# Kernel optimization log

Hardware: AMD Instinct MI355X
Metric: run time of the kernel (lower is better)

## Reference

```python
"""Hybrid streaming-encoder residual block (1 layer): parallel gated token mixers.

x (BATCH, SEQ, D_MODEL) float32 -> y (BATCH, SEQ, D_MODEL).
Each layer: h = RMSNorm(x); one combined input projection h @ w_in gives
  mixer A columns: q, k, v, SiLU gate  (chunked attention, 8 heads x 64, relative bias)
  mixer B columns: u, v, SiLU gate     (gMLP spatial gating, 4 groups x 128 ch, 128-pos chunks)
  branch gates: 2 x D_MODEL sigmoid logits.
Each branch output is multiplied by SiLU(its gate path), projected to D_MODEL, the
two projected branches are merged with per-channel sigmoid gates, then one output
projection and a residual add. A final RMSNorm closes the trunk.
"""
import jax, jax.numpy as jnp
from jax import lax
import numpy as np

D_MODEL = 1024
BATCH = 8
SEQ = 4096
DEPTH = 1

CHUNK = 64
EPS = 1e-6
N_HEADS_A = 8
HEAD_DIM_A = 64
D_A = N_HEADS_A * HEAD_DIM_A
N_PREV_CHUNKS = 8
BAND = (N_PREV_CHUNKS + 1) * CHUNK
REL_CLIP = 128
N_REL = 2 * REL_CLIP + 1
SGU_CHUNK = 128
N_GROUPS_B = 4
GROUP_DIM_B = 128
D_B = N_GROUPS_B * GROUP_DIM_B
SPLITS = (D_A, D_A, D_A, D_A, D_B, D_B, D_B, D_MODEL, D_MODEL)
D_IN = sum(SPLITS)
NEG_INF = -1e30


def rmsnorm(x, g):
    xf = x.astype(jnp.float32)
    y = xf * lax.rsqrt(jnp.mean(xf * xf, axis=-1, keepdims=True) + EPS)
    return (y * g.astype(jnp.float32)).astype(x.dtype)


def layernorm(x, g, b):
    xf = x.astype(jnp.float32)
    mu = jnp.mean(xf, axis=-1, keepdims=True)
    var = jnp.mean(jnp.square(xf - mu), axis=-1, keepdims=True)
    y = (xf - mu) * lax.rsqrt(var + EPS)
    return (y * g.astype(jnp.float32) + b.astype(jnp.float32)).astype(x.dtype)


def chunked_rel_attention(q, k, v, rel_bias):
    b, s, _ = q.shape
    nc = s // CHUNK
    qc = q.reshape(b, nc, CHUNK, N_HEADS_A, HEAD_DIM_A)

    def band(t):
        t = t.reshape(b, nc, CHUNK, N_HEADS_A, HEAD_DIM_A)
        tp = jnp.pad(t, ((0, 0), (N_PREV_CHUNKS, 0), (0, 0), (0, 0), (0, 0)))
        return jnp.concatenate([tp[:, j:j + nc] for j in range(N_PREV_CHUNKS + 1)], axis=2)

    kb, vb = band(k), band(v)
    q_off = jnp.arange(CHUNK)
    k_off = jnp.arange(BAND) - N_PREV_CHUNKS * CHUNK
    dist = q_off[:, None] - k_off[None, :]
    bias = rel_bias[:, jnp.clip(dist, -REL_CLIP, REL_CLIP) + REL_CLIP].astype(jnp.float32)
    key_chunk = jnp.arange(nc)[:, None] + k_off[None, :] // CHUNK
    valid = key_chunk >= 0
    scale = HEAD_DIM_A ** -0.5
    scores = jnp.einsum('bnqhd,bnkhd->bhnqk', qc, kb).astype(jnp.float32) * scale
    scores = scores + bias[None, :, None, :, :]
    scores = jnp.where(valid[None, None, :, None, :], scores, NEG_INF)
    p = jax.nn.softmax(scores, axis=-1).astype(v.dtype)
    out = jnp.einsum('bhnqk,bnkhd->bnqhd', p, vb)
    return out.reshape(b, s, D_A)


def spatial_gating(u, v, ln_g, ln_b, w_s, b_s):
    b, s, _ = v.shape
    nb = s // SGU_CHUNK
    vn = layernorm(v, ln_g, ln_b).reshape(b, nb, SGU_CHUNK, N_GROUPS_B, GROUP_DIM_B)
    tri = jnp.tril(jnp.ones((SGU_CHUNK, SGU_CHUNK), dtype=bool))
    w = jnp.where(tri[None], w_s, jnp.zeros_like(w_s))
    mixed = jnp.einsum('gts,bnsgc->bntgc', w, vn) + jnp.transpose(b_s)[:, :, None]
    return u * mixed.reshape(b, s, D_B)


def hybrid_layer(x, norm_g, w_in, b_gate, rel_bias, sgu_ln_g, sgu_ln_b, w_s, b_s, w_pa, w_pb, w_out):
    h = rmsnorm(x, norm_g)
    z = jnp.einsum('bsd,de->bse', h, w_in)
    idx = list(np.cumsum(SPLITS)[:-1])
    q, k, v, g_a, u_b, v_b, g_b, gate_a, gate_b = jnp.split(z, idx, axis=-1)
    y_a = chunked_rel_attention(q, k, v, rel_bias) * jax.nn.silu(g_a)
    y_b = spatial_gating(jax.nn.gelu(u_b), jax.nn.gelu(v_b), sgu_ln_g, sgu_ln_b, w_s, b_s) * jax.nn.silu(g_b)
    p_a = jnp.einsum('bse,ed->bsd', y_a, w_pa)
    p_b = jnp.einsum('bse,ed->bsd', y_b, w_pb)
    ga = jax.nn.sigmoid(gate_a + b_gate[:D_MODEL])
    gb = jax.nn.sigmoid(gate_b + b_gate[D_MODEL:])
    merged = ga * p_a + gb * p_b
    return x + jnp.einsum('bsd,de->bse', merged, w_out)


def setup_inputs(seed: int = 0) -> dict:
    key = jax.random.key(seed)
    ks = jax.random.split(key, 16)
    f32 = jnp.float32
    nrm = lambda k, shape, s: jax.random.normal(k, shape, f32) * s
    return {
        'x': jax.random.normal(ks[0], (BATCH, SEQ, D_MODEL), f32),
        'norm_g': 1.0 + nrm(ks[1], (DEPTH, D_MODEL), 0.05),
        'w_in': nrm(ks[2], (DEPTH, D_MODEL, D_IN), D_MODEL ** -0.5),
        'b_gate': nrm(ks[3], (DEPTH, 2 * D_MODEL), 0.1),
        'rel_bias': nrm(ks[4], (DEPTH, N_HEADS_A, N_REL), 0.5),
        'sgu_ln_g': 1.0 + nrm(ks[5], (DEPTH, D_B), 0.05),
        'sgu_ln_b': nrm(ks[6], (DEPTH, D_B), 0.05),
        'w_s': nrm(ks[7], (DEPTH, N_GROUPS_B, SGU_CHUNK, SGU_CHUNK), SGU_CHUNK ** -0.5),
        'b_s': 1.0 + nrm(ks[8], (DEPTH, N_GROUPS_B, SGU_CHUNK), 0.1),
        'w_pa': nrm(ks[9], (DEPTH, D_A, D_MODEL), D_A ** -0.5),
        'w_pb': nrm(ks[10], (DEPTH, D_B, D_MODEL), D_B ** -0.5),
        'w_out': nrm(ks[11], (DEPTH, D_MODEL, D_MODEL), D_MODEL ** -0.5),
        'final_g': 1.0 + nrm(ks[12], (D_MODEL,), 0.05),
    }


def reference(x, norm_g, w_in, b_gate, rel_bias, sgu_ln_g, sgu_ln_b, w_s, b_s, w_pa, w_pb, w_out, final_g):
    for l in range(DEPTH):
        x = hybrid_layer(x, norm_g[l], w_in[l], b_gate[l], rel_bias[l], sgu_ln_g[l], sgu_ln_b[l],
                         w_s[l], b_s[l], w_pa[l], w_pb[l], w_out[l])
    return rmsnorm(x, final_g)
```

## Files before the change

### kernel.hip

```cpp
#include <hip/hip_runtime.h>
#include <hip/hip_cooperative_groups.h>
#include <cstdio>
#include <cstdint>
namespace cg = cooperative_groups;
constexpr int NWAVES = 8;
constexpr int BATCH = 8, SEQ = 4096, D = 1024, M = BATCH * SEQ;
constexpr int DA = 512, DB = 512, DIN = 5632, NH = 8, HD = 64, NREL = 257;
constexpr float EPS = 1e-6f;
constexpr size_t MiB = 1u << 20;
constexpr size_t WS_RSTD = 1 * MiB;
constexpr size_t WS_WSB = 1 * MiB + 512 * 1024;
constexpr size_t WS_ROWSS = 2 * MiB;
constexpr size_t WS_WIN = 4 * MiB;
constexpr size_t WS_WP = 16 * MiB;
constexpr size_t WS_WO = 18 * MiB;
constexpr size_t WS_XB = 32 * MiB;
constexpr size_t WS_UB = 96 * MiB, WS_VB = 128 * MiB, WS_GB = 160 * MiB;
constexpr size_t WS_GTA = 192 * MiB, WS_GTB = 256 * MiB;
constexpr size_t WS_Y = 320 * MiB;
constexpr size_t WS_MRG = 384 * MiB;
constexpr size_t WS_END = 448 * MiB;
constexpr size_t DO_Q = 0, DO_K = 32 * MiB, DO_VT = 64 * MiB, DO_GA = 96 * MiB;

namespace pg8 {
#define PG8_LAS __attribute__((address_space(3)))
typedef unsigned short bf16_t;
typedef short bf16x8 __attribute__((ext_vector_type(8)));
typedef float f32x4 __attribute__((ext_vector_type(4)));
typedef unsigned u32x4 __attribute__((ext_vector_type(4)));
constexpr int BM = 256, BK = 64, HALF = 128, HTB = HALF * BK * 2  , STAGE_BYTES = 8 * HTB, NXCD = 8, WGM = 8;

__host__ __device__ __forceinline__ int lds_byte(int r, int c) { const int st = (r >> 4) * 2 + (c >> 5), rr = r & 15, cc = c & 31, ob = rr * 64 + cc * 2; return st * 1024 + (ob ^ (((ob >> 9) & 1) << 5)); }
__host__ __device__ __forceinline__ void stage_rc(int b, int& R, int& C) { const int st = b / 1024, sb = b % 1024, swz = sb ^ (((sb >> 9) & 1) << 5); R = (st >> 1) * 16 + swz / 64; C = (st & 1) * 32 + (swz % 64) / 2; }
__host__ __device__ __forceinline__ int perm32(int rho) { const int n = rho >> 4, i = rho & 15; return 8 * (i >> 2) + 4 * n + (i & 3); }

struct Unit { int pm, pn, kh; };
struct Gemm { const bf16_t* A; const bf16_t* Bt; int M, N, K, nt; size_t khstep; };

struct StaticOrder {
    int nM, nN, nwg, G, c;
    __host__ __device__ void init(int M, int N, int G_, int c_) { nM = M / BM; nN = N / BM; nwg = nM * nN; G = G_; c = c_; }
    __host__ __device__ bool next(int i, Unit& u) const {
        const long L = (long)i * G + c; if (L >= nwg) return false;
        int wgid = (int)L; { const int q = nwg / NXCD, r = nwg % NXCD, xcd = wgid % NXCD, off = wgid / NXCD; wgid = (xcd < r ? xcd * (q + 1) : r * (q + 1) + (xcd - r) * q) + off; }
        const int nig = WGM * nN, gid = wgid / nig, fm = gid * WGM, gsz = (nM - fm) < WGM ? (nM - fm) : WGM;
        u.pm = fm + ((wgid % nig) % gsz); u.pn = (wgid % nig) / gsz; u.kh = 0; return true;
    }
    __device__ __forceinline__ void a_ready(const Unit&) const {}
    __device__ __forceinline__ void done(const Unit&) const {}
};
struct SplitKOrder { StaticOrder B;
    __device__ bool next(int i, Unit& u) const { if (!B.next(i >> 1, u)) return false; u.kh = i & 1; return true; }
    __device__ __forceinline__ void a_ready(const Unit&) const {}
    __device__ __forceinline__ void done(const Unit&) const {}
};
typedef float f32x2_cv __attribute__((ext_vector_type(2))); typedef __bf16 bf16x2_cv __attribute__((ext_vector_type(2)));
__device__ __forceinline__ unsigned cvt_pk_bf16(float lo, float hi) { const f32x2_cv v = {lo, hi}; const bf16x2_cv b = __builtin_convertvector(v, bf16x2_cv); return __builtin_bit_cast(unsigned, b); }
typedef float f32x2 __attribute__((ext_vector_type(2)));

constexpr float LOG2E = 1.4426950408889634f;
constexpr float QSCALE = 0.125f * LOG2E;
__device__ __forceinline__ float sigm(float t) { return __builtin_amdgcn_rcpf(1.0f + __builtin_amdgcn_exp2f(-LOG2E * t)); }
__device__ __forceinline__ float bf_lo(unsigned w) { return __uint_as_float(w << 16); }
__device__ __forceinline__ float bf_hi(unsigned w) { return __uint_as_float(w & 0xffff0000u); }

struct EpiIn {
    static constexpr bool PERM = true, AFTER_DRAIN = false, MID = false;
    const float* rstd; const float* b_gate;
    unsigned char* ws; unsigned char* dout;
    __device__ __forceinline__ void operator()(const f32x4 (&acc)[2][2][4][2], const Unit& u, int wr, int wc, int fr, int fq) const {
        const int pn = u.pn, row0 = u.pm * BM + wr * 64 + fr, lc = wc * 32 + 8 * fq;
        if (pn < 4) {
            bf16_t* base = (bf16_t*)(dout + (pn < 2 ? DO_Q : DO_K)); const float sc = pn < 2 ? QSCALE : 1.0f; const int col0 = (pn & 1) * 256 + lc;
#pragma unroll
            for (int ai = 0; ai < 2; ++ai)
#pragma unroll
                for (int m = 0; m < 4; ++m) { bf16_t* rowp = base + (size_t)(row0 + ai * HALF + m * 16) * 512 + col0; const float s = rstd[row0 + ai * HALF + m * 16] * sc;
#pragma unroll
                    for (int bj = 0; bj < 2; ++bj) { const f32x4 v0 = acc[ai][bj][m][0] * s, v1 = acc[ai][bj][m][1] * s;
                        u32x4 w; w.x = cvt_pk_bf16(v0[0], v0[1]); w.y = cvt_pk_bf16(v0[2], v0[3]); w.z = cvt_pk_bf16(v1[0], v1[1]); w.w = cvt_pk_bf16(v1[2], v1[3]);
                        *(u32x4*)(rowp + bj * HALF) = w; } }
        } else if (pn < 6) {
#pragma unroll
            for (int ai = 0; ai < 2; ++ai)
#pragma unroll
                for (int m = 0; m < 4; ++m) { const int row = row0 + ai * HALF + m * 16, b = row >> 12, t = row & 4095; const float s = rstd[row0 + ai * HALF + m * 16];
#pragma unroll
                    for (int bj = 0; bj < 2; ++bj) { const int c0 = (pn - 4) * 256 + bj * HALF + lc;
                        bf16_t* p = (bf16_t*)(dout + DO_VT) + (((size_t)(b * 512 + c0)) << 12) + t;
#pragma unroll
                        for (int n = 0; n < 2; ++n)
#pragma unroll
                            for (int i = 0; i < 4; i += 2) { const unsigned w = cvt_pk_bf16(acc[ai][bj][m][n][i] * s, acc[ai][bj][m][n][i + 1] * s);
                                p[(size_t)(4 * n + i) << 12] = (bf16_t)(w & 0xffffu); p[(size_t)(4 * n + i + 1) << 12] = (bf16_t)(w >> 16); } } }
        } else if (pn < 14) {
            const int seg = (pn - 6) >> 1; bf16_t* base = (bf16_t*)(seg == 0 ? dout + DO_GA : ws + WS_UB + (size_t)(seg - 1) * (WS_VB - WS_UB));
            const bool gl = (seg == 1 || seg == 2); const float a1 = gl ? 1.5957691216057308f : 1.0f, a3 = gl ? 1.5957691216057308f * 0.044715f : 0.0f;
            const int col0 = (pn & 1) * 256 + lc;
#pragma unroll
            for (int ai = 0; ai < 2; ++ai)
#pragma unroll
                for (int m = 0; m < 4; ++m) { bf16_t* rowp = base + (size_t)(row0 + ai * HALF + m * 16) * 512 + col0; const float s = rstd[row0 + ai * HALF + m * 16];
#pragma unroll
                    for (int bj = 0; bj < 2; ++bj) { float o[8];
#pragma unroll
                        for (int n = 0; n < 2; ++n)
#pragma unroll
                            for (int i = 0; i < 4; ++i) { const float v = acc[ai][bj][m][n][i] * s; o[4 * n + i] = v * sigm(v * (a1 + a3 * v * v)); }
                        u32x4 w; w.x = cvt_pk_bf16(o[0], o[1]); w.y = cvt_pk_bf16(o[2], o[3]); w.z = cvt_pk_bf16(o[4], o[5]); w.w = cvt_pk_bf16(o[6], o[7]);
                        *(u32x4*)(rowp + bj * HALF) = w; } }
        } else {
            bf16_t* base = (bf16_t*)(ws + (pn < 18 ? WS_GTA : WS_GTB)); const int col0 = ((pn - 14) & 3) * 256 + lc, bcol0 = (pn - 14) * 256 + lc;
#pragma unroll
            for (int ai = 0; ai < 2; ++ai)
#pragma unroll
                for (int m = 0; m < 4; ++m) { bf16_t* rowp = base + (size_t)(row0 + ai * HALF + m * 16) * 1024 + col0; const float s = rstd[row0 + ai * HALF + m * 16];
#pragma unroll
                    for (int bj = 0; bj < 2; ++bj) { float o[8];
#pragma unroll
                        for (int n = 0; n < 2; ++n) { const f32x4 bvv = *(const f32x4*)(b_gate + bcol0 + bj * HALF + 4 * n);
#pragma unroll
                            for (int i = 0; i < 4; ++i) o[4 * n + i] = sigm(acc[ai][bj][m][n][i] * s + bvv[i]); }
                        u32x4 w; w.x = cvt_pk_bf16(o[0], o[1]); w.y = cvt_pk_bf16(o[2], o[3]); w.z = cvt_pk_bf16(o[4], o[5]); w.w = cvt_pk_bf16(o[6], o[7]);
                        *(u32x4*)(rowp + bj * HALF) = w; } }
        }
    }
};

struct EpiMerge {
    static constexpr bool PERM = true, AFTER_DRAIN = false, MID = true;
    const bf16_t *GTA, *GTB; bf16_t* O;
    __device__ __forceinline__ void mid(f32x4 (&acc)[2][2][4][2], const Unit& u, int wr, int wc, int fr, int fq) const {
        const int row0 = u.pm * BM + wr * 64 + fr, col0 = u.pn * BM + wc * 32 + 8 * fq;
#pragma unroll
        for (int ai = 0; ai < 2; ++ai)
#pragma unroll
            for (int m = 0; m < 4; ++m) { const size_t off = (size_t)(row0 + ai * HALF + m * 16) * 1024 + col0;
#pragma unroll
                for (int bj = 0; bj < 2; ++bj) { const u32x4 a = *(const u32x4*)(GTA + off + bj * HALF), b = *(const u32x4*)(GTB + off + bj * HALF);
#pragma unroll
                    for (int j = 0; j < 4; ++j) { const float r0 = bf_lo(a[j]) * __builtin_amdgcn_rcpf(bf_lo(b[j])), r1 = bf_hi(a[j]) * __builtin_amdgcn_rcpf(bf_hi(b[j]));
                        acc[ai][bj][m][j >> 1][(j & 1) * 2] *= r0; acc[ai][bj][m][j >> 1][(j & 1) * 2 + 1] *= r1; } }
                asm volatile("" ::: "memory"); }
    }
    __device__ __forceinline__ void operator()(const f32x4 (&acc)[2][2][4][2], const Unit& u, int wr, int wc, int fr, int fq) const {
        const int row0 = u.pm * BM + wr * 64 + fr, col0 = u.pn * BM + wc * 32 + 8 * fq;
#pragma unroll
        for (int ai = 0; ai < 2; ++ai)
#pragma unroll
            for (int m = 0; m < 4; ++m) { const size_t off = (size_t)(row0 + ai * HALF + m * 16) * 1024 + col0;
#pragma unroll
                for (int bj = 0; bj < 2; ++bj) { const u32x4 b = *(const u32x4*)(GTB + off + bj * HALF); u32x4 w;
#pragma unroll
                    for (int j = 0; j < 4; ++j) w[j] = cvt_pk_bf16(acc[ai][bj][m][j >> 1][(j & 1) * 2] * bf_lo(b[j]), acc[ai][bj][m][j >> 1][(j & 1) * 2 + 1] * bf_hi(b[j]));
                    *(u32x4*)(O + off + bj * HALF) = w; } }
    }
};

struct EpiOut {
    static constexpr bool PERM = false, AFTER_DRAIN = false, MID = false;
    const float* x; const float* fg; float* out; float* rowss;
    __device__ __forceinline__ void operator()(const f32x4 (&acc)[2][2][4][2], const Unit& u, int wr, int wc, int fr, int fq) const {
        const int row0 = u.pm * BM + wr * 64 + fr, col0 = u.pn * BM + wc * 32 + 4 * fq;
        f32x4 gv[2][2];
#pragma unroll
        for (int bj = 0; bj < 2; ++bj)
#pragma unroll
            for (int n = 0; n < 2; ++n) gv[bj][n] = *(const f32x4*)(fg + col0 + bj * HALF + n * 16);
#pragma unroll
        for (int ai = 0; ai < 2; ++ai)
#pragma unroll
            for (int m = 0; m < 4; ++m) { const int row = row0 + ai * HALF + m * 16; const size_t off = (size_t)row * 1024 + col0; float ss = 0.f;
#pragma unroll
                for (int bj = 0; bj < 2; ++bj)
#pragma unroll
                    for (int n = 0; n < 2; ++n) { const f32x4 v = acc[ai][bj][m][n] + *(const f32x4*)(x + off + bj * HALF + n * 16);
                        ss += (v[0] * v[0] + v[1] * v[1]) + (v[2] * v[2] + v[3] * v[3]); *(f32x4*)(out + off + bj * HALF + n * 16) = v * gv[bj][n]; }
// ... 186 lines not shown
    for (;;) {
        sum = 0u; cnt = 0u; mine = 0u;
#pragma unroll
        for (unsigned j = 0; j < 16; ++j) { const unsigned c = xb_ld(&bar[XB_XCNT(j)]); sum += c; cnt += (c > 0u) ? 1u : 0u; mine = (j == x) ? c : mine; }
        if (sum == G) break;
        __builtin_amdgcn_s_sleep(1);
        if ((++sp & 255u) == 0u) { if (xb_ld(&bar[XB_TMO])) break; if (sp > XB_SPIN_CAP) { atomicAdd(&bar[XB_TMO], 1u); break; } }
    }
    nloc = mine > 0u ? mine : 1u; nx = cnt > 0u ? cnt : 1u;
}

__device__ __forceinline__ void xcd_barrier(const XcdBarrier& b) {
    asm volatile("s_waitcnt vmcnt(0)" ::: "memory");
    __syncthreads();
    if (threadIdx.x == 0) {
        unsigned* bar = b.bar;
        __builtin_amdgcn_s_waitcnt(0);
        unsigned nloc = b.st[0], nx = b.st[1];
        if (nloc == 0u) { xcd_barrier_complete(bar, b.x, nloc, nx); b.st[0] = nloc; b.st[1] = nx; }
        const unsigned old = xb_add(&bar[XB_XSUB(b.x)], 1u);
        const unsigned gen = old / nloc;
        if (old + 1u == (gen + 1u) * nloc) {
            __builtin_amdgcn_fence(__ATOMIC_RELEASE, "agent");
            asm volatile("s_waitcnt vmcnt(0)" ::: "memory");
            const unsigned og = xb_add(&bar[XB_TOP], 1u);
            const unsigned tg = og / nx;
            if (og + 1u == (tg + 1u) * nx) xb_add(&bar[XB_TOPGEN], 1u);
            else XB_SPIN(xb_ld(&bar[XB_TOPGEN]) == tg, bar);
            __builtin_amdgcn_fence(__ATOMIC_ACQUIRE, "agent");
            xb_add(&bar[XB_XGEN(b.x)], 1u);
            asm volatile("s_waitcnt vmcnt(0)" ::: "memory");
        } else {
            XB_SPIN(xb_ld(&bar[XB_XGEN(b.x)]) == gen, bar);
            __builtin_amdgcn_fence(__ATOMIC_ACQUIRE, "agent");
            asm volatile("s_waitcnt vmcnt(0)" ::: "memory");
        }
    }
    __syncthreads();
}

struct Args { const float* in[13]; float* out; unsigned char* ws; int ph_lo, ph_hi; };

__device__ __forceinline__ void p0_transpose_item(const float* W, int N, bf16* WT, int ldo, int koff, const float* scale, LAS float* scr, int item, int lane) {
    const int nblk = N / 32, kb = item / nblk, nb = item % nblk, k0 = 64 * kb, n0 = 32 * nb;
#pragma unroll 8
    for (int i = 0; i < 32; ++i) { const int kk = 2 * i + (lane >> 5); const float sc = scale ? scale[k0 + kk] : 1.0f; scr[kk * 33 + (lane & 31)] = W[(size_t)(k0 + kk) * N + n0 + (lane & 31)] * sc; }
    LDS_WAIT(); asm volatile("" ::: "memory");
    const int c = lane & 7;
#pragma unroll
    for (int j = 0; j < 4; ++j) { const int n = (lane >> 3) + 8 * j; const LAS float* s = scr + (8 * c) * 33 + n;
        v4u o; o.x = pk2(s[0 * 33], s[1 * 33]); o.y = pk2(s[2 * 33], s[3 * 33]); o.z = pk2(s[4 * 33], s[5 * 33]); o.w = pk2(s[6 * 33], s[7 * 33]);
        *(GAS v4u*)(WT + (size_t)(n0 + n) * ldo + koff + k0 + 8 * c) = o; }
    LDS_WAIT(); asm volatile("" ::: "memory");
}
__device__ __forceinline__ void p0_prologue(const Args& a, LAS unsigned char* lds, int gw, int NGW, int wave, int lane) {
    unsigned char* ws = a.ws;
    LAS float* scr = (LAS float*)(lds + wave * 16384);
    constexpr int I_IN = (D / 64) * (DIN / 32), I_P = (512 / 64) * (D / 32), I_O = (D / 64) * (D / 32);
    constexpr int NITEMS = I_IN + 2 * I_P + I_O;
    for (int it = gw; it < NITEMS; it += NGW) {
        int r = it;
        if (r < I_IN) { p0_transpose_item(a.in[2], DIN, (bf16*)(ws + WS_WIN), D, 0, a.in[1], scr, r, lane); continue; } r -= I_IN;
        if (r < I_P) { p0_transpose_item(a.in[9], D, (bf16*)(ws + WS_WP), D, 0, nullptr, scr, r, lane); continue; } r -= I_P;
        if (r < I_P) { p0_transpose_item(a.in[10], D, (bf16*)(ws + WS_WP), D, 512, nullptr, scr, r, lane); continue; } r -= I_P;
        p0_transpose_item(a.in[11], D, (bf16*)(ws + WS_WO), D, 0, nullptr, scr, r, lane);
    }
    { const float* w = a.in[7]; bf16* o = (bf16*)(ws + WS_WSB);
      for (int i = gw * 64 + lane; i < 4 * 128 * 128; i += NGW * 64) { const int t = (i >> 7) & 127, s = i & 127; o[i] = (bf16)f2bf(s <= t ? w[i] : 0.0f); } }
    const float* x = a.in[0]; bf16* xb = (bf16*)(ws + WS_XB); float* rstd = (float*)(ws + WS_RSTD);
    const int rows_per = (M + NGW - 1) / NGW;
    for (int m = gw * rows_per; m < M && m < (gw + 1) * rows_per; ++m) {
        const GAS f32x4* xr = (const GAS f32x4*)(x + (size_t)m * D) + lane;
        f32x4 v[4]; float s = 0.f;
#pragma unroll
        for (int j = 0; j < 4; ++j) { v[j] = xr[64 * j]; s += (v[j].x * v[j].x + v[j].y * v[j].y) + (v[j].z * v[j].z + v[j].w * v[j].w); }
        s = wave_sum(s);
        if (lane == 0) rstd[m] = 1.0f / sqrtf(s * (1.0f / D) + EPS);
        GAS unsigned long long* o8 = (GAS unsigned long long*)(xb + (size_t)m * D) + lane;
#pragma unroll
        for (int j = 0; j < 4; ++j) o8[64 * j] = (unsigned long long)pk2(v[j].x, v[j].y) | ((unsigned long long)pk2(v[j].z, v[j].w) << 32);
    }
}

__device__ __forceinline__ void attn_phase(const bf16* Q, const bf16* Kb, const bf16* Vt, const bf16* GA, bf16* Y, const float* rel_bias, LAS float* tab, int gw, int NGW, int tid, int lane) {
    for (int i = tid; i < NH * NREL; i += NWAVES * 64) { const int h = i / NREL, j = i - h * NREL; tab[h * 260 + j] = rel_bias[i] * LOG2E; }
    __syncthreads();
    const int r32 = lane & 31, hi = lane >> 5;
    for (int item = gw; item < BATCH * NH * 64; item += NGW) {
        const int bh = item >> 6, c = item & 63, b = bh >> 3, h = bh & 7;
        const int tok0 = b * SEQ + c * 64;
        bf16x8 qf[2][4];
#pragma unroll
        for (int qb = 0; qb < 2; ++qb)
#pragma unroll
            for (int d0 = 0; d0 < 4; ++d0) qf[qb][d0] = *(const bf16x8*)(Q + (size_t)(tok0 + qb * 32 + r32) * 512 + h * 64 + d0 * 16 + hi * 8);
        f32x16 o[2][2];
#pragma unroll
        for (int x = 0; x < 2; ++x)
#pragma unroll
            for (int y = 0; y < 2; ++y)
#pragma unroll
                for (int i = 0; i < 16; ++i) o[x][y][i] = 0.f;
        float mrow[2] = {-1e30f, -1e30f}, lrow[2] = {0.f, 0.f};
        const LAS float* tb = tab + h * 260;
        const float cfar = tb[256];
        const int jstart = c < 8 ? 8 - c : 0;
        for (int blk = jstart * 2; blk < 18; ++blk) {
            const int j = blk >> 1, koff = (j - 8) * 64 + (blk & 1) * 32;
            const int kt = c * 64 + koff;
            bf16x8 kf[4];
#pragma unroll
            for (int d0 = 0; d0 < 4; ++d0) kf[d0] = *(const bf16x8*)(Kb + (size_t)(b * SEQ + kt + r32) * 512 + h * 64 + d0 * 16 + hi * 8);
            bf16x8 vf[2][2];
#pragma unroll
            for (int db = 0; db < 2; ++db)
#pragma unroll
                for (int s = 0; s < 2; ++s) { const bf16* vp = Vt + (((size_t)(bh * 64 + db * 32 + r32)) << 12) + kt + 16 * s + 4 * hi;
                    const v2u lo = *(const v2u*)vp, hv = *(const v2u*)(vp + 8); v4u w; w.x = lo.x; w.y = lo.y; w.z = hv.x; w.w = hv.y; vf[db][s] = __builtin_bit_cast(bf16x8, w); }
            f32x16 sc[2];
            const float init = j < 6 ? cfar : 0.f;
#pragma unroll
            for (int qb = 0; qb < 2; ++qb) {
#pragma unroll
                for (int i = 0; i < 16; ++i) sc[qb][i] = init;
#pragma unroll
                for (int d0 = 0; d0 < 4; ++d0) sc[qb] = __builtin_amdgcn_mfma_f32_32x32x16_bf16(kf[d0], qf[qb][d0], sc[qb], 0, 0, 0);
            }
            if (j >= 6) {
#pragma unroll
                for (int qb = 0; qb < 2; ++qb)
#pragma unroll
                    for (int i = 0; i < 16; ++i) { int dist = (qb * 32 + r32) - (koff + crow(i, hi)); dist = dist < -128 ? -128 : (dist > 128 ? 128 : dist); sc[qb][i] += tb[dist + 128]; }
            }
            bf16x8 pf[2][2];
#pragma unroll
            for (int qb = 0; qb < 2; ++qb) {
                float mx = sc[qb][0];
#pragma unroll
                for (int i = 1; i < 16; ++i) mx = fmaxf(mx, sc[qb][i]);
                mx = fmaxf(mx, __shfl_xor(mx, 32));
                const float mnew = fmaxf(mrow[qb], mx), alpha = __builtin_amdgcn_exp2f(mrow[qb] - mnew);
                mrow[qb] = mnew;
                float ps = 0.f;
#pragma unroll
                for (int i = 0; i < 16; ++i) { const float p = __builtin_amdgcn_exp2f(sc[qb][i] - mnew); sc[qb][i] = p; ps += p; }
                lrow[qb] = lrow[qb] * alpha + ps;
#pragma unroll
                for (int db = 0; db < 2; ++db)
#pragma unroll
                    for (int i = 0; i < 16; ++i) o[db][qb][i] *= alpha;
#pragma unroll
                for (int s = 0; s < 2; ++s) { v4u w;
                    w.x = cvt_pk_bf16(sc[qb][8 * s + 0], sc[qb][8 * s + 1]); w.y = cvt_pk_bf16(sc[qb][8 * s + 2], sc[qb][8 * s + 3]);
                    w.z = cvt_pk_bf16(sc[qb][8 * s + 4], sc[qb][8 * s + 5]); w.w = cvt_pk_bf16(sc[qb][8 * s + 6], sc[qb][8 * s + 7]);
                    pf[qb][s] = __builtin_bit_cast(bf16x8, w); }
            }
#pragma unroll
            for (int db = 0; db < 2; ++db)
#pragma unroll
                for (int qb = 0; qb < 2; ++qb)
#pragma unroll
                    for (int s = 0; s < 2; ++s) o[db][qb] = __builtin_amdgcn_mfma_f32_32x32x16_bf16(vf[db][s], pf[qb][s], o[db][qb], 0, 0, 0);
        }
#pragma unroll
        for (int qb = 0; qb < 2; ++qb) {
            const float l = lrow[qb] + __shfl_xor(lrow[qb], 32), inv = 1.0f / l;
            const size_t tok = (size_t)(tok0 + qb * 32 + r32);
#pragma unroll
            for (int db = 0; db < 2; ++db)
#pragma unroll
                for (int g4 = 0; g4 < 4; ++g4) { const int d = h * 64 + db * 32 + 8 * g4 + 4 * hi;
                    const v2u g = *(const v2u*)(GA + tok * 512 + d); v2u w;
                    w.x = cvt_pk_bf16(o[db][qb][4 * g4 + 0] * inv * bf_lo(g.x), o[db][qb][4 * g4 + 1] * inv * bf_hi(g.x));
                    w.y = cvt_pk_bf16(o[db][qb][4 * g4 + 2] * inv * bf_lo(g.y), o[db][qb][4 * g4 + 3] * inv * bf_hi(g.y));
                    *(v2u*)(Y + tok * 1024 + d) = w; }
        }
    }
}

constexpr int SGU_PITCH = 264;
__device__ __forceinline__ void sgu_phase(const bf16* UB, const bf16* VB, const bf16* GB, bf16* Y, const float* ln_g, const float* ln_b, const bf16* Wsb, const float* b_s,
                                          LAS unsigned char* img, int first, int step, int wave, int lane) {
    const int r32 = lane & 31, hi = lane >> 5;
    for (int unit = first; unit < M / 128; unit += step) {
        const int tok0 = unit * 128;
        float gam[8], bet[8];
#pragma unroll
        for (int e = 0; e < 8; ++e) { gam[e] = ln_g[lane + 64 * e]; bet[e] = ln_b[lane + 64 * e]; }
        for (int tt = 0; tt < 8; ++tt) {
            const int s0 = wave * 16 + tt * 2;
            float v0[8], v1[8], a0 = 0.f, a1 = 0.f;
#pragma unroll
            for (int e = 0; e < 8; ++e) { v0[e] = __uint_as_float((unsigned)VB[(size_t)(tok0 + s0) * 512 + lane + 64 * e] << 16); v1[e] = __uint_as_float((unsigned)VB[(size_t)(tok0 + s0 + 1) * 512 + lane + 64 * e] << 16); a0 += v0[e]; a1 += v1[e]; }
            const float mu0 = wave_sum(a0) * (1.0f / 512.0f), mu1 = wave_sum(a1) * (1.0f / 512.0f);
            float q0 = 0.f, q1 = 0.f;
#pragma unroll
            for (int e = 0; e < 8; ++e) { v0[e] -= mu0; v1[e] -= mu1; q0 += v0[e] * v0[e]; q1 += v1[e] * v1[e]; }
            const float r0 = 1.0f / sqrtf(wave_sum(q0) * (1.0f / 512.0f) + EPS), r1 = 1.0f / sqrtf(wave_sum(q1) * (1.0f / 512.0f) + EPS);
#pragma unroll
            for (int e = 0; e < 8; ++e) *(LAS unsigned*)(img + (lane + 64 * e) * SGU_PITCH + s0 * 2) = cvt_pk_bf16(v0[e] * r0 * gam[e] + bet[e], v1[e] * r1 * gam[e] + bet[e]);
        }
        __syncthreads();
        const int g = wave >> 1, ch = wave & 1;
        bf16x8 af[2][8];
#pragma unroll
        for (int cb = 0; cb < 2; ++cb)
#pragma unroll
            for (int kk = 0; kk < 8; ++kk) { const LAS unsigned char* p = img + (g * 128 + ch * 64 + cb * 32 + r32) * SGU_PITCH + kk * 32 + hi * 16;
                const v2u lo = *(const LAS v2u*)p, hv = *(const LAS v2u*)(p + 8); v4u w; w.x = lo.x; w.y = lo.y; w.z = hv.x; w.w = hv.y; af[cb][kk] = __builtin_bit_cast(bf16x8, w); }
#pragma unroll
        for (int tb = 0; tb < 4; ++tb) {
            f32x16 acc[2];
#pragma unroll
            for (int cb = 0; cb < 2; ++cb)
#pragma unroll
                for (int i = 0; i < 16; ++i) acc[cb][i] = 0.f;
            const int t = tb * 32 + r32;
#pragma unroll
            for (int kk = 0; kk < 2 * tb + 2; ++kk) {
                const bf16x8 bfr = *(const bf16x8*)(Wsb + (size_t)(g * 128 + t) * 128 + kk * 16 + hi * 8);
#pragma unroll
                for (int cb = 0; cb < 2; ++cb) acc[cb] = __builtin_amdgcn_mfma_f32_32x32x16_bf16(af[cb][kk], bfr, acc[cb], 0, 0, 0);
            }
            const float bs = b_s[g * 128 + t]; const size_t tok = (size_t)(tok0 + t);
#pragma unroll
            for (int cb = 0; cb < 2; ++cb)
#pragma unroll
                for (int g4 = 0; g4 < 4; ++g4) { const int cc = g * 128 + ch * 64 + cb * 32 + 8 * g4 + 4 * hi;
                    const v2u uu = *(const v2u*)(UB + tok * 512 + cc), gg = *(const v2u*)(GB + tok * 512 + cc); v2u w;
                    w.x = cvt_pk_bf16(bf_lo(uu.x) * (acc[cb][4 * g4 + 0] + bs) * bf_lo(gg.x), bf_hi(uu.x) * (acc[cb][4 * g4 + 1] + bs) * bf_hi(gg.x));
                    w.y = cvt_pk_bf16(bf_lo(uu.y) * (acc[cb][4 * g4 + 2] + bs) * bf_lo(gg.y), bf_hi(uu.y) * (acc[cb][4 * g4 + 3] + bs) * bf_hi(gg.y));
                    *(v2u*)(Y + tok * 1024 + 512 + cc) = w; }
        }
        __syncthreads();
    }
}

__device__ __forceinline__ void final_phase(float* out, const float* rowss, int gw, int NGW, int lane) {
    for (int m = gw; m < M; m += NGW) {
        const f32x4* rp = (const f32x4*)rowss + m;
        const f32x4 a = rp[0], b = rp[M], c = rp[2 * M], d = rp[3 * M];
        const float ss = (((a.x + a.y) + (a.z + a.w)) + ((b.x + b.y) + (b.z + b.w))) + (((c.x + c.y) + (c.z + c.w)) + ((d.x + d.y) + (d.z + d.w)));
        const float r = 1.0f / sqrtf(ss * (1.0f / D) + EPS);
        GAS f32x4* o = (GAS f32x4*)(out + (size_t)m * D) + lane;
#pragma unroll
        for (int j = 0; j < 4; ++j) o[64 * j] = o[64 * j] * r;
    }
}

__device__ __forceinline__ void ph1(unsigned char* ws, unsigned char* dout, const float* b_gate, LAS unsigned char* lds, int G, int bx) {
    pg8::Gemm g{(const bf16*)(ws + WS_XB), (const bf16*)(ws + WS_WIN), M, DIN, D, D / 64, 0}; pg8::StaticOrder S; S.init(M, DIN, G, bx);
    pg8::EpiIn E{(const float*)(ws + WS_RSTD), b_gate, ws, dout};
    pg8::gemm_phase<pg8::EpiIn, pg8::StaticOrder, PG8_ALIGN, PG8_SP2>(lds, g, S, E);
}
__device__ __forceinline__ void ph2(const Args& args, unsigned char* ws, unsigned char* dout, LAS unsigned char* lds, int G, int bx, int gw, int NGW, int tid, int wave, int lane) {
    __syncthreads();
    sgu_phase((const bf16*)(ws + WS_UB), (const bf16*)(ws + WS_VB), (const bf16*)(ws + WS_GB), (bf16*)(ws + WS_Y), args.in[5], args.in[6], (const bf16*)(ws + WS_WSB), args.in[8],
              lds, bx, G, wave, lane);
    attn_phase((const bf16*)(dout + DO_Q), (const bf16*)(dout + DO_K), (const bf16*)(dout + DO_VT), (const bf16*)(dout + DO_GA), (bf16*)(ws + WS_Y), args.in[4],
               (LAS float*)lds, gw, NGW, tid, lane);
    __syncthreads();
}
__device__ __forceinline__ void ph3(unsigned char* ws, LAS unsigned char* lds, int G, int bx) {
    pg8::Gemm g{(const bf16*)(ws + WS_Y), (const bf16*)(ws + WS_WP), M, D, D, 8, 1024}; pg8::SplitKOrder S; S.B.init(M, D, G, bx);
    pg8::EpiMerge E{(const bf16*)(ws + WS_GTA), (const bf16*)(ws + WS_GTB), (bf16*)(ws + WS_MRG)};
    pg8::gemm_phase<pg8::EpiMerge, pg8::SplitKOrder, PG8_ALIGN, PG8_SP2>(lds, g, S, E);
}
__device__ __forceinline__ void ph4(const Args& args, unsigned char* ws, LAS unsigned char* lds, int G, int bx) {
    pg8::Gemm g{(const bf16*)(ws + WS_MRG), (const bf16*)(ws + WS_WO), M, D, D, D / 64, 0}; pg8::StaticOrder S; S.init(M, D, G, bx);
    pg8::EpiOut E{args.in[0], args.in[12], args.out, (float*)(ws + WS_ROWSS)};
    pg8::gemm_phase<pg8::EpiOut, pg8::StaticOrder, PG8_ALIGN, PG8_SP2>(lds, g, S, E);
}

__global__ void __launch_bounds__(NWAVES * 64, 2) fwd_mega(Args args) {
    extern __shared__ __attribute__((aligned(16))) unsigned char lds_raw[];
    LAS unsigned char* lds = (LAS unsigned char*)lds_raw;
    cg::grid_group grid = cg::this_grid();
    const int tid = threadIdx.x, lane = tid & 63, wave = __builtin_amdgcn_readfirstlane(tid >> 6);
    const int G = gridDim.x, bx = blockIdx.x;
    const int gw = bx * NWAVES + wave, NGW = G * NWAVES;
    unsigned char* ws = args.ws; unsigned char* dout = (unsigned char*)args.out;
    const int lo = args.ph_lo, hi = args.ph_hi;
    volatile LAS unsigned* bst = (volatile LAS unsigned*)(lds + LDS_BYTES - 64);
    if (tid < 2) bst[tid] = 0u;
    __syncthreads();
    XcdBarrier bar; bar.bar = (unsigned*)ws; bar.x = 0; bar.st = nullptr;
    if (hi - lo > 1) bar = xcd_barrier_post((unsigned*)ws, bst);
#ifndef PH_MASK
#define PH_MASK 63
#endif
#define IN(k) (((PH_MASK >> (k)) & 1) && lo <= (k) && (k) < hi)
#define SEAM(k) do { if (IN(k) && IN((k) + 1)) { if ((k) == 0) { \
    asm volatile("s_waitcnt vmcnt(0)" ::: "memory"); __syncthreads(); \
    if (tid == 0) { __builtin_amdgcn_fence(__ATOMIC_RELEASE, "agent"); asm volatile("s_waitcnt vmcnt(0)" ::: "memory"); } \
    grid.sync(); \
    if (tid == 0) { __builtin_amdgcn_fence(__ATOMIC_ACQUIRE, "agent"); asm volatile("s_waitcnt vmcnt(0)" ::: "memory"); } \
    __syncthreads(); } else xcd_barrier(bar); } } while (0)
#define REPS(k) ((k) == REP_PHASE)

    if (IN(0)) { p0_prologue(args, lds, gw, NGW, wave, lane); if (REPS(0)) p0_prologue(args, lds, gw, NGW, wave, lane); __syncthreads(); }
    SEAM(0);
    if (IN(1)) { ph1(ws, dout, args.in[3], lds, G, bx); if (REPS(1)) ph1(ws, dout, args.in[3], lds, G, bx); }
    SEAM(1);
    if (IN(2)) { ph2(args, ws, dout, lds, G, bx, gw, NGW, tid, wave, lane); if (REPS(2)) ph2(args, ws, dout, lds, G, bx, gw, NGW, tid, wave, lane); }
    SEAM(2);
    if (IN(3)) { ph3(ws, lds, G, bx); if (REPS(3)) ph3(ws, lds, G, bx); }
    SEAM(3);
    if (IN(4)) { ph4(args, ws, lds, G, bx); if (REPS(4)) ph4(args, ws, lds, G, bx); }
    SEAM(4);
    if (IN(5)) final_phase(args.out, (const float*)(ws + WS_ROWSS), gw, NGW, lane);
#undef IN
#undef SEAM
#undef REPS
}

#ifndef MK_N_LAUNCHES
#define MK_N_LAUNCHES 1
#endif
extern "C" void kernel_launch(void* const* d_in, const int* in_sizes, int n_in, void* d_out, int out_size, void* d_ws, size_t ws_size, hipStream_t stream) {
    static int grid = 0;
    if (grid == 0) {
        if (n_in != 13 || in_sizes[0] != M * D || out_size != M * D || ws_size < WS_END) { fprintf(stderr, "kernel_launch: unexpected shapes (n_in %d, in0 %d, out %d, ws %zu); nothing launched\n", n_in, n_in > 0 ? in_sizes[0] : -1, out_size, ws_size); grid = -1; return; }
        int dev = 0, cus = 0, per_cu = 0;
        if (hipGetDevice(&dev) != hipSuccess || hipDeviceGetAttribute(&cus, hipDeviceAttributeMultiprocessorCount, dev) != hipSuccess) { fprintf(stderr, "kernel_launch: device query failed\n"); grid = -1; return; }
        if (hipFuncSetAttribute((const void*)fwd_mega, hipFuncAttributeMaxDynamicSharedMemorySize, LDS_BYTES) != hipSuccess) { fprintf(stderr, "kernel_launch: hipFuncSetAttribute failed\n"); grid = -1; return; }
        if (hipOccupancyMaxActiveBlocksPerMultiprocessor(&per_cu, (const void*)fwd_mega, NWAVES * 64, LDS_BYTES) != hipSuccess || per_cu < 1) { fprintf(stderr, "kernel_launch: occupancy query says %d blocks per CU\n", per_cu); per_cu = 1; }
        (void)hipGetLastError();
        grid = cus * per_cu;
    }
    if (grid < 0) return;
    if (hipMemsetAsync(d_ws, 0, 16384, stream) != hipSuccess) { fprintf(stderr, "kernel_launch: hipMemsetAsync failed\n"); return; }
    Args a{};
    for (int i = 0; i < 13; ++i) a.in[i] = (const float*)d_in[i];
    a.out = (float*)d_out; a.ws = (unsigned char*)d_ws;
#if MK_N_LAUNCHES == 1
    a.ph_lo = 0; a.ph_hi = 6;
    void* kargs[] = {&a};
    hipError_t e = hipLaunchCooperativeKernel((const void*)fwd_mega, dim3(grid), dim3(NWAVES * 64), kargs, LDS_BYTES, stream);
    if (e != hipSuccess) fprintf(stderr, "kernel_launch: cooperative launch failed: %s (grid %d)\n", hipGetErrorString(e), grid);
#else
    for (int p = 0; p < 6; ++p) { a.ph_lo = p; a.ph_hi = p + 1; hipLaunchKernelGGL(fwd_mega, dim3(grid), dim3(NWAVES * 64), LDS_BYTES, stream, a); }
#endif
}
```

Before: 921.3 us.

## Retile Q/K/V to MFMA fragment layout and restructure chunked attention loop

The input-projection epilogue now writes Q, K and V in a per-head, 32-token fragment-tiled layout, so attention loads each fragment as one contiguous 16-byte-per-lane read. The attention loop precomputes per-head relative-bias tiles in LDS, folds the bias into the MFMA accumulator init, prefetches the next K block, and uses a lazy-rescale online softmax that only rescales when the max grows past a threshold. The SGU LayerNorm statistics are computed in a separate vectorized pass. This relies on the grid being a multiple of 64 so each workgroup maps to a single head, and adds a launch-time check that refuses to launch otherwise.

```diff
diff --git a/kernel.hip b/kernel.hip
--- a/kernel.hip
+++ b/kernel.hip
@@ -71,28 +71,32 @@
     __device__ __forceinline__ void operator()(const f32x4 (&acc)[2][2][4][2], const Unit& u, int wr, int wc, int fr, int fq) const {
         const int pn = u.pn, row0 = u.pm * BM + wr * 64 + fr, lc = wc * 32 + 8 * fq;
         if (pn < 4) {
-            bf16_t* base = (bf16_t*)(dout + (pn < 2 ? DO_Q : DO_K)); const float sc = pn < 2 ? QSCALE : 1.0f; const int col0 = (pn & 1) * 256 + lc;
+            bf16_t* base = (bf16_t*)(dout + (pn < 2 ? DO_Q : DO_K)); const float sc = pn < 2 ? QSCALE : 1.0f;
 #pragma unroll
             for (int ai = 0; ai < 2; ++ai)
 #pragma unroll
-                for (int m = 0; m < 4; ++m) { bf16_t* rowp = base + (size_t)(row0 + ai * HALF + m * 16) * 512 + col0; const float s = rstd[row0 + ai * HALF + m * 16] * sc;
-#pragma unroll
-                    for (int bj = 0; bj < 2; ++bj) { const f32x4 v0 = acc[ai][bj][m][0] * s, v1 = acc[ai][bj][m][1] * s;
+                for (int m = 0; m < 4; ++m) { const int row = row0 + ai * HALF + m * 16; const float s = rstd[row] * sc;
+                    const size_t rowterm = ((size_t)((row >> 12) * 1024 + ((row & 4095) >> 5)) << 11) + (row & 31) * 8;
+#pragma unroll
+                    for (int bj = 0; bj < 2; ++bj) { const int hcol = (pn & 1) * 4 + bj * 2 + (lc >> 6), d8 = (lc & 63) >> 3;
+                        const f32x4 v0 = acc[ai][bj][m][0] * s, v1 = acc[ai][bj][m][1] * s;
                         u32x4 w; w.x = cvt_pk_bf16(v0[0], v0[1]); w.y = cvt_pk_bf16(v0[2], v0[3]); w.z = cvt_pk_bf16(v1[0], v1[1]); w.w = cvt_pk_bf16(v1[2], v1[3]);
-                        *(u32x4*)(rowp + bj * HALF) = w; } }
+                        *(u32x4*)(base + rowterm + ((size_t)hcol << 18) + d8 * 256) = w; } }
         } else if (pn < 6) {
+            bf16_t* base = (bf16_t*)(dout + DO_VT);
 #pragma unroll
             for (int ai = 0; ai < 2; ++ai)
 #pragma unroll
-                for (int m = 0; m < 4; ++m) { const int row = row0 + ai * HALF + m * 16, b = row >> 12, t = row & 4095; const float s = rstd[row0 + ai * HALF + m * 16];
+                for (int m = 0; m < 4; ++m) { const int row = row0 + ai * HALF + m * 16, k = row & 31; const float s = rstd[row];
+                    const size_t rowterm = ((size_t)((row >> 12) * 1024 + ((row & 4095) >> 5)) << 11) + (k >> 4) * 512 + ((k >> 2) & 1) * 256 + ((k >> 3) & 1) * 4 + (k & 3);
 #pragma unroll
                     for (int bj = 0; bj < 2; ++bj) { const int c0 = (pn - 4) * 256 + bj * HALF + lc;
-                        bf16_t* p = (bf16_t*)(dout + DO_VT) + (((size_t)(b * 512 + c0)) << 12) + t;
+                        bf16_t* p = base + rowterm + ((size_t)(c0 >> 6) << 18) + ((c0 >> 5) & 1) * 1024 + (c0 & 31) * 8;
 #pragma unroll
                         for (int n = 0; n < 2; ++n)
 #pragma unroll
                             for (int i = 0; i < 4; i += 2) { const unsigned w = cvt_pk_bf16(acc[ai][bj][m][n][i] * s, acc[ai][bj][m][n][i + 1] * s);
-                                p[(size_t)(4 * n + i) << 12] = (bf16_t)(w & 0xffffu); p[(size_t)(4 * n + i + 1) << 12] = (bf16_t)(w >> 16); } } }
+                                p[(4 * n + i) * 8] = (bf16_t)(w & 0xffffu); p[(4 * n + i + 1) * 8] = (bf16_t)(w >> 16); } } }
         } else if (pn < 14) {
             const int seg = (pn - 6) >> 1; bf16_t* base = (bf16_t*)(seg == 0 ? dout + DO_GA : ws + WS_UB + (size_t)(seg - 1) * (WS_VB - WS_UB));
             const bool gl = (seg == 1 || seg == 2); const float a1 = gl ? 1.5957691216057308f : 1.0f, a3 = gl ? 1.5957691216057308f * 0.044715f : 0.0f;
@@ -445,18 +449,29 @@
     }
 }
 
-__device__ __forceinline__ void attn_phase(const bf16* Q, const bf16* Kb, const bf16* Vt, const bf16* GA, bf16* Y, const float* rel_bias, LAS float* tab, int gw, int NGW, int tid, int lane) {
-    for (int i = tid; i < NH * NREL; i += NWAVES * 64) { const int h = i / NREL, j = i - h * NREL; tab[h * 260 + j] = rel_bias[i] * LOG2E; }
+__device__ __forceinline__ float xhalf_max(float m) { auto rr = __builtin_amdgcn_permlane32_swap(__float_as_uint(m), __float_as_uint(m), false, false); return fmaxf(__uint_as_float(rr[0]), __uint_as_float(rr[1])); }
+__device__ __forceinline__ float xhalf_sum(float m) { auto rr = __builtin_amdgcn_permlane32_swap(__float_as_uint(m), __float_as_uint(m), false, false); return __uint_as_float(rr[0]) + __uint_as_float(rr[1]); }
+constexpr float ATT_THR = 8.0f;
+__device__ __forceinline__ void attn_phase(const bf16* Q, const bf16* Kb, const bf16* Vt, const bf16* GA, bf16* Y, const float* rel_bias, LAS float* BT, int gw, int NGW, int tid, int lane) {
+    asm volatile("" : "+v"(lane), "+v"(tid));
+    const int hh = (gw >> 6) & 7;
+    for (int idx = tid; idx < 6 * 2 * 4 * 64 * 4; idx += NWAVES * 64) { const int e = idx & 3, ln = (idx >> 2) & 63, g = (idx >> 8) & 3, qb = (idx >> 10) & 1, nb = idx >> 11;
+        int dist = (qb * 32 + (ln & 31)) - ((nb - 4) * 32 + crow(4 * g + e, ln >> 5)); dist = dist < -128 ? -128 : (dist > 128 ? 128 : dist);
+        BT[idx] = rel_bias[hh * NREL + dist + 128] * LOG2E; }
+    const float cfar = rel_bias[hh * NREL + 256] * LOG2E;
     __syncthreads();
     const int r32 = lane & 31, hi = lane >> 5;
     for (int item = gw; item < BATCH * NH * 64; item += NGW) {
         const int bh = item >> 6, c = item & 63, b = bh >> 3, h = bh & 7;
         const int tok0 = b * SEQ + c * 64;
+        const unsigned flane = (unsigned)(lane * 16);
+        const unsigned galane = (unsigned)(r32 * 1024 + hi * 8), ylane = (unsigned)(r32 * 2048 + hi * 8);
         bf16x8 qf[2][4];
-#pragma unroll
-        for (int qb = 0; qb < 2; ++qb)
-#pragma unroll
-            for (int d0 = 0; d0 < 4; ++d0) qf[qb][d0] = *(const bf16x8*)(Q + (size_t)(tok0 + qb * 32 + r32) * 512 + h * 64 + d0 * 16 + hi * 8);
+        { const char* qb_ = (const char*)Q + ((size_t)(bh * 128 + c * 2) << 12);
+#pragma unroll
+          for (int qb = 0; qb < 2; ++qb)
+#pragma unroll
+            for (int d0 = 0; d0 < 4; ++d0) qf[qb][d0] = *(const bf16x8*)((qb_ + (qb * 4096 + d0 * 1024)) + flane); }
         f32x16 o[2][2];
 #pragma unroll
         for (int x = 0; x < 2; ++x)
@@ -464,104 +479,117 @@
             for (int y = 0; y < 2; ++y)
 #pragma unroll
                 for (int i = 0; i < 16; ++i) o[x][y][i] = 0.f;
-        float mrow[2] = {-1e30f, -1e30f}, lrow[2] = {0.f, 0.f};
-        const LAS float* tb = tab + h * 260;
-        const float cfar = tb[256];
+        float mref[2] = {0.f, 0.f}, lrow[2] = {0.f, 0.f};
         const int jstart = c < 8 ? 8 - c : 0;
+#define ATT_LOAD_K(BLK, KF) do { const char* kb_ = (const char*)Kb + ((size_t)(bh * 128 + c * 2 + (BLK) - 16) << 12);     \
+            _Pragma("unroll") for (int d0 = 0; d0 < 4; ++d0) KF[d0] = *(const bf16x8*)((kb_ + d0 * 1024) + flane); } while (0)
+#define ATT_LOAD_V(BLK, VF) do { const char* vb_ = (const char*)Vt + ((size_t)(bh * 128 + c * 2 + (BLK) - 16) << 12); \
+            _Pragma("unroll") for (int db = 0; db < 2; ++db) _Pragma("unroll") for (int s = 0; s < 2; ++s) VF[db][s] = *(const bf16x8*)((vb_ + (db * 2 + s) * 1024) + flane); } while (0)
+        bf16x8 kf[4];
+        ATT_LOAD_K(jstart * 2, kf);
         for (int blk = jstart * 2; blk < 18; ++blk) {
-            const int j = blk >> 1, koff = (j - 8) * 64 + (blk & 1) * 32;
-            const int kt = c * 64 + koff;
-            bf16x8 kf[4];
-#pragma unroll
-            for (int d0 = 0; d0 < 4; ++d0) kf[d0] = *(const bf16x8*)(Kb + (size_t)(b * SEQ + kt + r32) * 512 + h * 64 + d0 * 16 + hi * 8);
+            const bool first = (blk == jstart * 2);
             bf16x8 vf[2][2];
+            ATT_LOAD_V(blk, vf);
+            bf16x8 kfn[4];
+            if (blk + 1 < 18) ATT_LOAD_K(blk + 1, kfn);
+#pragma unroll
+            for (int qb = 0; qb < 2; ++qb) {
+                f32x16 sc;
+                if (blk < 12) { const float cm = cfar - mref[qb];
+#pragma unroll
+                    for (int i = 0; i < 16; ++i) sc[i] = cm;
+                } else { const LAS f32x4* bt = (const LAS f32x4*)BT + ((blk - 12) * 2 + qb) * 256 + lane;
+#pragma unroll
+                    for (int g = 0; g < 4; ++g) { const f32x4 t = bt[g * 64]; sc[4 * g] = t[0] - mref[qb]; sc[4 * g + 1] = t[1] - mref[qb]; sc[4 * g + 2] = t[2] - mref[qb]; sc[4 * g + 3] = t[3] - mref[qb]; }
+                }
+#pragma unroll
+                for (int d0 = 0; d0 < 4; ++d0) sc = __builtin_amdgcn_mfma_f32_32x32x16_bf16(kf[d0], qf[qb][d0], sc, 0, 0, 0);
+                float ma = fmaxf(fmaxf(sc[0], sc[1]), sc[2]), mb = fmaxf(fmaxf(sc[3], sc[4]), sc[5]);
+                ma = fmaxf(fmaxf(ma, sc[6]), sc[7]); mb = fmaxf(fmaxf(mb, sc[8]), sc[9]); ma = fmaxf(fmaxf(ma, sc[10]), sc[11]); mb = fmaxf(fmaxf(mb, sc[12]), sc[13]); ma = fmaxf(fmaxf(ma, sc[14]), sc[15]);
+                const float mx = xhalf_max(fmaxf(ma, mb));
+                if (first) {
+                    mref[qb] += mx;
+#pragma unroll
+                    for (int i = 0; i < 16; ++i) sc[i] -= mx;
+                } else if (__builtin_expect(__any(mx > ATT_THR), 0)) {
+                    const float dl = fmaxf(mx, 0.f), alpha = __builtin_amdgcn_exp2f(-dl);
+                    mref[qb] += dl; lrow[qb] *= alpha;
+#pragma unroll
+                    for (int i = 0; i < 16; ++i) sc[i] -= dl;
+#pragma unroll
+                    for (int db = 0; db < 2; ++db)
+#pragma unroll
+                        for (int i = 0; i < 16; ++i) o[db][qb][i] *= alpha;
+                }
+                float ps = 0.f;
+#pragma unroll
+                for (int i = 0; i < 16; ++i) { const float p = __builtin_amdgcn_exp2f(sc[i]); sc[i] = p; ps += p; }
+                lrow[qb] += ps;
+#pragma unroll
+                for (int s = 0; s < 2; ++s) { v4u w;
+                    w.x = cvt_pk_bf16(sc[8 * s + 0], sc[8 * s + 1]); w.y = cvt_pk_bf16(sc[8 * s + 2], sc[8 * s + 3]);
+                    w.z = cvt_pk_bf16(sc[8 * s + 4], sc[8 * s + 5]); w.w = cvt_pk_bf16(sc[8 * s + 6], sc[8 * s + 7]);
+                    const bf16x8 pfr = __builtin_bit_cast(bf16x8, w);
+#pragma unroll
+                    for (int db = 0; db < 2; ++db) o[db][qb] = __builtin_amdgcn_mfma_f32_32x32x16_bf16(vf[db][s], pfr, o[db][qb], 0, 0, 0); }
+                __builtin_amdgcn_sched_barrier(0);
+            }
+            if (blk + 1 < 18) {
+#pragma unroll
+                for (int d0 = 0; d0 < 4; ++d0) kf[d0] = kfn[d0];
+            }
+        }
+#pragma unroll
+        for (int qb = 0; qb < 2; ++qb) {
+            const float l = xhalf_sum(lrow[qb]), inv = 1.0f / l;
+            const char* ga_ = (const char*)GA + ((size_t)(tok0 + qb * 32) * 512 + h * 64) * 2; char* y_ = (char*)Y + ((size_t)(tok0 + qb * 32) * 1024 + h * 64) * 2;
 #pragma unroll
             for (int db = 0; db < 2; ++db)
 #pragma unroll
-                for (int s = 0; s < 2; ++s) { const bf16* vp = Vt + (((size_t)(bh * 64 + db * 32 + r32)) << 12) + kt + 16 * s + 4 * hi;
-                    const v2u lo = *(const v2u*)vp, hv = *(const v2u*)(vp + 8); v4u w; w.x = lo.x; w.y = lo.y; w.z = hv.x; w.w = hv.y; vf[db][s] = __builtin_bit_cast(bf16x8, w); }
-            f32x16 sc[2];
-            const float init = j < 6 ? cfar : 0.f;
-#pragma unroll
-            for (int qb = 0; qb < 2; ++qb) {
-#pragma unroll
-                for (int i = 0; i < 16; ++i) sc[qb][i] = init;
-#pragma unroll
-                for (int d0 = 0; d0 < 4; ++d0) sc[qb] = __builtin_amdgcn_mfma_f32_32x32x16_bf16(kf[d0], qf[qb][d0], sc[qb], 0, 0, 0);
-            }
-            if (j >= 6) {
-#pragma unroll
-                for (int qb = 0; qb < 2; ++qb)
-#pragma unroll
-                    for (int i = 0; i < 16; ++i) { int dist = (qb * 32 + r32) - (koff + crow(i, hi)); dist = dist < -128 ? -128 : (dist > 128 ? 128 : dist); sc[qb][i] += tb[dist + 128]; }
-            }
-            bf16x8 pf[2][2];
-#pragma unroll
-            for (int qb = 0; qb < 2; ++qb) {
-                float mx = sc[qb][0];
-#pragma unroll
-                for (int i = 1; i < 16; ++i) mx = fmaxf(mx, sc[qb][i]);
-                mx = fmaxf(mx, __shfl_xor(mx, 32));
-                const float mnew = fmaxf(mrow[qb], mx), alpha = __builtin_amdgcn_exp2f(mrow[qb] - mnew);
-                mrow[qb] = mnew;
-                float ps = 0.f;
-#pragma unroll
-                for (int i = 0; i < 16; ++i) { const float p = __builtin_amdgcn_exp2f(sc[qb][i] - mnew); sc[qb][i] = p; ps += p; }
-                lrow[qb] = lrow[qb] * alpha + ps;
-#pragma unroll
-                for (int db = 0; db < 2; ++db)
-#pragma unroll
-                    for (int i = 0; i < 16; ++i) o[db][qb][i] *= alpha;
-#pragma unroll
-                for (int s = 0; s < 2; ++s) { v4u w;
-                    w.x = cvt_pk_bf16(sc[qb][8 * s + 0], sc[qb][8 * s + 1]); w.y = cvt_pk_bf16(sc[qb][8 * s + 2], sc[qb][8 * s + 3]);
-                    w.z = cvt_pk_bf16(sc[qb][8 * s + 4], sc[qb][8 * s + 5]); w.w = cvt_pk_bf16(sc[qb][8 * s + 6], sc[qb][8 * s + 7]);
-                    pf[qb][s] = __builtin_bit_cast(bf16x8, w); }
-            }
-#pragma unroll
-            for (int db = 0; db < 2; ++db)
-#pragma unroll
-                for (int qb = 0; qb < 2; ++qb)
-#pragma unroll
-                    for (int s = 0; s < 2; ++s) o[db][qb] = __builtin_amdgcn_mfma_f32_32x32x16_bf16(vf[db][s], pf[qb][s], o[db][qb], 0, 0, 0);
-        }
-#pragma unroll
-        for (int qb = 0; qb < 2; ++qb) {
-            const float l = lrow[qb] + __shfl_xor(lrow[qb], 32), inv = 1.0f / l;
-            const size_t tok = (size_t)(tok0 + qb * 32 + r32);
-#pragma unroll
-            for (int db = 0; db < 2; ++db)
-#pragma unroll
-                for (int g4 = 0; g4 < 4; ++g4) { const int d = h * 64 + db * 32 + 8 * g4 + 4 * hi;
-                    const v2u g = *(const v2u*)(GA + tok * 512 + d); v2u w;
+                for (int g4 = 0; g4 < 4; ++g4) { const int dofs = (db * 32 + 8 * g4) * 2;
+                    const v2u g = *(const v2u*)((ga_ + dofs) + galane); v2u w;
                     w.x = cvt_pk_bf16(o[db][qb][4 * g4 + 0] * inv * bf_lo(g.x), o[db][qb][4 * g4 + 1] * inv * bf_hi(g.x));
                     w.y = cvt_pk_bf16(o[db][qb][4 * g4 + 2] * inv * bf_lo(g.y), o[db][qb][4 * g4 + 3] * inv * bf_hi(g.y));
-                    *(v2u*)(Y + tok * 1024 + d) = w; }
+                    *(v2u*)((y_ + dofs) + ylane) = w; }
         }
     }
+#undef ATT_LOAD_K
+#undef ATT_LOAD_V
 }
 
 constexpr int SGU_PITCH = 264;
 __device__ __forceinline__ void sgu_phase(const bf16* UB, const bf16* VB, const bf16* GB, bf16* Y, const float* ln_g, const float* ln_b, const bf16* Wsb, const float* b_s,
                                           LAS unsigned char* img, int first, int step, int wave, int lane) {
+    asm volatile("" : "+v"(lane));
     const int r32 = lane & 31, hi = lane >> 5;
     for (int unit = first; unit < M / 128; unit += step) {
         const int tok0 = unit * 128;
+        LAS float* stats = (LAS float*)(img + 512 * SGU_PITCH);
+#pragma unroll 1
+        for (int hb = 0; hb < 2; ++hb) { v4u raw[8];
+#pragma unroll
+          for (int tt = 0; tt < 8; ++tt) raw[tt] = *(const v4u*)(VB + (size_t)(tok0 + wave * 16 + hb * 8 + tt) * 512 + lane * 8);
+#pragma unroll
+          for (int tt = 0; tt < 8; ++tt) { float a = 0.f, q = 0.f;
+#pragma unroll
+              for (int j = 0; j < 4; ++j) { const float x0 = bf_lo(raw[tt][j]), x1 = bf_hi(raw[tt][j]); a += x0 + x1; q += x0 * x0 + x1 * x1; }
+              a = wave_sum(a) * (1.0f / 512.0f); q = wave_sum(q) * (1.0f / 512.0f);
+              if (lane == 0) { stats[(wave * 16 + hb * 8 + tt) * 2] = a; stats[(wave * 16 + hb * 8 + tt) * 2 + 1] = 1.0f / sqrtf(fmaxf(q - a * a, 0.f) + EPS); } } }
+        LDS_WAIT();
         float gam[8], bet[8];
 #pragma unroll
         for (int e = 0; e < 8; ++e) { gam[e] = ln_g[lane + 64 * e]; bet[e] = ln_b[lane + 64 * e]; }
-        for (int tt = 0; tt < 8; ++tt) {
-            const int s0 = wave * 16 + tt * 2;
-            float v0[8], v1[8], a0 = 0.f, a1 = 0.f;
-#pragma unroll
-            for (int e = 0; e < 8; ++e) { v0[e] = __uint_as_float((unsigned)VB[(size_t)(tok0 + s0) * 512 + lane + 64 * e] << 16); v1[e] = __uint_as_float((unsigned)VB[(size_t)(tok0 + s0 + 1) * 512 + lane + 64 * e] << 16); a0 += v0[e]; a1 += v1[e]; }
-            const float mu0 = wave_sum(a0) * (1.0f / 512.0f), mu1 = wave_sum(a1) * (1.0f / 512.0f);
-            float q0 = 0.f, q1 = 0.f;
-#pragma unroll
-            for (int e = 0; e < 8; ++e) { v0[e] -= mu0; v1[e] -= mu1; q0 += v0[e] * v0[e]; q1 += v1[e] * v1[e]; }
-            const float r0 = 1.0f / sqrtf(wave_sum(q0) * (1.0f / 512.0f) + EPS), r1 = 1.0f / sqrtf(wave_sum(q1) * (1.0f / 512.0f) + EPS);
-#pragma unroll
-            for (int e = 0; e < 8; ++e) *(LAS unsigned*)(img + (lane + 64 * e) * SGU_PITCH + s0 * 2) = cvt_pk_bf16(v0[e] * r0 * gam[e] + bet[e], v1[e] * r1 * gam[e] + bet[e]);
+#pragma unroll 2
+        for (int tt = 0; tt < 16; tt += 2) {
+            const int s0 = wave * 16 + tt;
+            unsigned short h0[8], h1[8];
+#pragma unroll
+            for (int e = 0; e < 8; ++e) { h0[e] = VB[(size_t)(tok0 + s0) * 512 + lane + 64 * e]; h1[e] = VB[(size_t)(tok0 + s0 + 1) * 512 + lane + 64 * e]; }
+            const f32x4 st = *(const LAS f32x4*)(stats + s0 * 2);
+#pragma unroll
+            for (int e = 0; e < 8; ++e) { const float x0 = __uint_as_float((unsigned)h0[e] << 16), x1 = __uint_as_float((unsigned)h1[e] << 16);
+                *(LAS unsigned*)(img + (lane + 64 * e) * SGU_PITCH + s0 * 2) = cvt_pk_bf16((x0 - st[0]) * st[1] * gam[e] + bet[e], (x1 - st[2]) * st[3] * gam[e] + bet[e]); }
         }
         __syncthreads();
         const int g = wave >> 1, ch = wave & 1;
@@ -618,10 +646,23 @@
 }
 __device__ __forceinline__ void ph2(const Args& args, unsigned char* ws, unsigned char* dout, LAS unsigned char* lds, int G, int bx, int gw, int NGW, int tid, int wave, int lane) {
     __syncthreads();
+#ifndef NO_SGU
     sgu_phase((const bf16*)(ws + WS_UB), (const bf16*)(ws + WS_VB), (const bf16*)(ws + WS_GB), (bf16*)(ws + WS_Y), args.in[5], args.in[6], (const bf16*)(ws + WS_WSB), args.in[8],
               lds, bx, G, wave, lane);
+#if REP_PHASE == 20
+    sgu_phase((const bf16*)(ws + WS_UB), (const bf16*)(ws + WS_VB), (const bf16*)(ws + WS_GB), (bf16*)(ws + WS_Y), args.in[5], args.in[6], (const bf16*)(ws + WS_WSB), args.in[8],
+              lds, bx, G, wave, lane);
+#endif
+#endif
+#ifndef NO_ATT
     attn_phase((const bf16*)(dout + DO_Q), (const bf16*)(dout + DO_K), (const bf16*)(dout + DO_VT), (const bf16*)(dout + DO_GA), (bf16*)(ws + WS_Y), args.in[4],
                (LAS float*)lds, gw, NGW, tid, lane);
+#if REP_PHASE == 21
+    __syncthreads();
+    attn_phase((const bf16*)(dout + DO_Q), (const bf16*)(dout + DO_K), (const bf16*)(dout + DO_VT), (const bf16*)(dout + DO_GA), (bf16*)(ws + WS_Y), args.in[4],
+               (LAS float*)lds, gw, NGW, tid, lane);
+#endif
+#endif
     __syncthreads();
 }
 __device__ __forceinline__ void ph3(unsigned char* ws, LAS unsigned char* lds, int G, int bx) {
@@ -690,6 +731,7 @@
         if (hipOccupancyMaxActiveBlocksPerMultiprocessor(&per_cu, (const void*)fwd_mega, NWAVES * 64, LDS_BYTES) != hipSuccess || per_cu < 1) { fprintf(stderr, "kernel_launch: occupancy query says %d blocks per CU\n", per_cu); per_cu = 1; }
         (void)hipGetLastError();
         grid = cus * per_cu;
+        if (grid % 64 != 0) { fprintf(stderr, "kernel_launch: grid %d is not a multiple of 64 (the attention phase keeps one head per workgroup)\n", grid); grid = -1; return; }
     }
     if (grid < 0) return;
     if (hipMemsetAsync(d_ws, 0, 16384, stream) != hipSuccess) { fprintf(stderr, "kernel_launch: hipMemsetAsync failed\n"); return; }
```

Result: faster. 849.6 us (-7.8%).
